# Kernel optimization log

Measured on AMD Instinct MI355X. Metric: run time of the kernel, lower is better.

Reference implementation:

```python
import jax, jax.numpy as jnp
from jax import lax
import numpy as np

D_MODEL = 1024
BATCH = 4
SEQ = 4096
DEPTH = 4
DEC_BATCH = 8
DEC_SEQ = 8192

N_EVEN = (DEPTH + 1) // 2
N_ODD = DEPTH // 2
NORM_EPS = 1e-6
CHUNK = 64
Q_BLOCK = 128

GLA_HEADS = 4
GLA_DK = D_MODEL // 8
GLA_DV = D_MODEL // 4
GLA_LR = 16
GLA_GATE_NORM = 16.0
GLA_K_TOT = GLA_HEADS * GLA_DK
GLA_V_TOT = GLA_HEADS * GLA_DV

POOL_GROUPS = 4
POOL_WINDOWS = (2, 4, 8, 16)
POOL_DG = D_MODEL // 8
POOL_W = POOL_GROUPS * POOL_DG

MLA_HEADS = 8
MLA_NOPE = D_MODEL // 16
MLA_ROPE = D_MODEL // 32
MLA_DV = D_MODEL // 16
MLA_Q_LORA = 3 * D_MODEL // 8
MLA_KV_LORA = D_MODEL // 4
MLA_W = MLA_HEADS * MLA_DV
ROPE_THETA = 10000.0

ML_HEADS = 4
ML_DH = D_MODEL // 8
ML_W = ML_HEADS * ML_DH

E_SPLITS = (GLA_K_TOT, GLA_K_TOT, GLA_V_TOT, GLA_V_TOT, 2 * GLA_LR, POOL_W, POOL_W)
E_COLS = sum(E_SPLITS)
E_OUT = GLA_V_TOT + POOL_W
O_SPLITS = (MLA_Q_LORA, MLA_KV_LORA, MLA_ROPE, MLA_W, ML_W, ML_W, ML_W, ML_W, 4 * ML_HEADS, ML_W)
O_COLS = sum(O_SPLITS)
O_OUT = MLA_W + ML_W


F32 = jnp.float32


def rmsnorm(x, g):
    xf = x.astype(F32)
    y = xf * lax.rsqrt(jnp.mean(xf * xf, axis=-1, keepdims=True) + NORM_EPS) * g.astype(F32)
    return y.astype(x.dtype)


def head_rmsnorm(o, g):
    y = o * lax.rsqrt(jnp.mean(o * o, axis=-1, keepdims=True) + NORM_EPS) * g.astype(F32)
    B, H, S, d = y.shape
    return y.transpose(0, 2, 1, 3).reshape(B, S, H * d)


def split_cols(z, sizes):
    idx = [int(i) for i in np.cumsum(sizes)[:-1]]
    return jnp.split(z, idx, axis=-1)


def to_heads(t, n_heads):
    B, S, _ = t.shape
    return t.reshape(B, S, n_heads, -1).transpose(0, 2, 1, 3)


def flip_seq(t):
    return jnp.flip(t, axis=2)


def chunk_first(t):
    B, H, S = t.shape[:3]
    t = t.reshape(B, H, S // CHUNK, CHUNK, *t.shape[3:])
    return jnp.moveaxis(t, 2, 0)


def chunk_last(t):
    t = jnp.moveaxis(t, 0, 2)
    B, H, N, L = t.shape[:4]
    return t.reshape(B, H, N * L, *t.shape[4:])


def gla_scan(q, k, v, log_a, inclusive):
    B, H, S, dk = q.shape
    dv = v.shape[-1]
    mask = jnp.tril(jnp.ones((CHUNK, CHUNK), bool), 0 if inclusive else -1)

    def step(state, inp):
        qc, kc, vc, ac = inp
        b = jnp.cumsum(ac, axis=-2)
        b_last = b[..., -1:, :]
        qe = qc * jnp.exp(b)
        a = jnp.einsum('bhid,bhjd->bhij', qe, kc * jnp.exp(-b))
        a = jnp.where(mask, a, 0.0)
        o = jnp.einsum('bhij,bhjv->bhiv', a, vc) + jnp.einsum('bhid,bhdv->bhiv', qe, state)
        state = (jnp.exp(b_last)[..., 0, :, None] * state
                 + jnp.einsum('bhjd,bhjv->bhdv', kc * jnp.exp(b_last - b), vc))
        return state, o

    init = jnp.zeros((B, H, dk, dv), F32)
    _, o = lax.scan(step, init, (chunk_first(q), chunk_first(k), chunk_first(v), chunk_first(log_a)))
    return chunk_last(o)


def mlstm_scan(q, k, v, log_i, log_f, inclusive):
    B, H, S, dk = q.shape
    dv = v.shape[-1]
    mask = jnp.tril(jnp.ones((CHUNK, CHUNK), bool), 0 if inclusive else -1)

    def step(carry, inp):
        C, n, m = carry
        qc, kc, vc, li, lf = inp
        b = jnp.cumsum(lf, axis=-1)
        g = b[..., -1]
        d = jnp.where(mask, b[..., :, None] - b[..., None, :] + li[..., None, :], -jnp.inf)
        inter = b + m[..., None]
        m_t = jnp.maximum(inter, jnp.max(d, axis=-1))
        s = jnp.einsum('bhid,bhjd->bhij', qc, kc) * jnp.exp(d - m_t[..., None])
        e = jnp.exp(inter - m_t)
        num = jnp.einsum('bhij,bhjv->bhiv', s, vc) + e[..., None] * jnp.einsum('bhid,bhdv->bhiv', qc, C)
        den = jnp.sum(s, axis=-1) + e * jnp.einsum('bhid,bhd->bhi', qc, n)
        h = num / jnp.maximum(jnp.abs(den), jnp.exp(-m_t))[..., None]
        lw = g[..., None] - b + li
        m_new = jnp.maximum(g + m, jnp.max(lw, axis=-1))
        wk = jnp.exp(lw - m_new[..., None])
        decay = jnp.exp(g + m - m_new)
        C = decay[..., None, None] * C + jnp.einsum('bhj,bhjd,bhjv->bhdv', wk, kc, vc)
        n = decay[..., None] * n + jnp.einsum('bhj,bhjd->bhd', wk, kc)
        return (C, n, m_new), h

    init = (jnp.zeros((B, H, dk, dv), F32), jnp.zeros((B, H, dk), F32), jnp.zeros((B, H), F32))
    _, h = lax.scan(step, init, (chunk_first(q), chunk_first(k), chunk_first(v),
                                 chunk_first(log_i), chunk_first(log_f)))
    return chunk_last(h)


def multiscale_pool(u, pool_w, pool_scale):
    B, S, _ = u.shape
    ug = u.astype(F32).reshape(B, S, POOL_GROUPS, POOL_DG)
    cs = jnp.concatenate([jnp.zeros_like(ug[:, :1]), jnp.cumsum(ug, axis=1)], axis=1)
    pos = jnp.arange(S)
    outs = []
    for gi, w in enumerate(POOL_WINDOWS):
        lo = jnp.clip(pos - w // 2, 0, S)
        hi = jnp.clip(pos + w // 2, 0, S)
        csg = cs[:, :, gi]
        win_sum = jnp.take(csg, hi, axis=1) - jnp.take(csg, lo, axis=1)
        cnt = (hi - lo).astype(F32)[None, :, None]
        outs.append(win_sum / cnt - ug[:, :, gi])
    pooled = jnp.stack(outs, axis=2)
    mixed = jnp.einsum('bsgc,gcd->bsgd', pooled, pool_w.astype(F32)).reshape(B, S, POOL_W)
    return mixed * pool_scale.astype(F32)


def rope_tables(S):
    inv = ROPE_THETA ** (-jnp.arange(0, MLA_ROPE, 2, dtype=F32) / MLA_ROPE)
    ang = jnp.arange(S, dtype=F32)[:, None] * inv[None, :]
    return jnp.cos(ang), jnp.sin(ang)


def apply_rope(x, cos, sin):
    xf = x.astype(F32)
    x1, x2 = jnp.split(xf, 2, axis=-1)
    return jnp.concatenate([x1 * cos - x2 * sin, x2 * cos + x1 * sin], axis=-1).astype(x.dtype)


def mla_attention(q_nope, q_rope, k_nope, k_rope, v):
    B, S, H, _ = q_nope.shape
    scale = (MLA_NOPE + MLA_ROPE) ** -0.5
    nb = S // Q_BLOCK

    def blocks(t):
        return jnp.moveaxis(t.reshape(B, nb, Q_BLOCK, *t.shape[2:]), 1, 0)

    def attend(qs):
        qn, qr = qs
        s = (jnp.einsum('bqhd,bkhd->bhqk', qn, k_nope, preferred_element_type=F32)
             + jnp.einsum('bqhr,bkr->bhqk', qr, k_rope, preferred_element_type=F32)) * scale
        p = jax.nn.softmax(s, axis=-1)
        return jnp.einsum('bhqk,bkhd->bqhd', p.astype(v.dtype), v)

    o = lax.map(attend, (blocks(q_nope), blocks(q_rope)))
    return jnp.moveaxis(o, 0, 1).reshape(B, S, H * MLA_DV)


def even_layer(h, w_in, a_up, a_bias, gla_norm_g, pool_w, pool_scale, w_out):
    B, S, _ = h.shape
    z = h @ w_in
    q, k, v, gla_gate, a_lr, pool_u, pool_gate = split_cols(z, E_SPLITS)
    q = to_heads(q, GLA_HEADS).astype(F32) * GLA_DK ** -0.5
    k = to_heads(k, GLA_HEADS).astype(F32)
    v = to_heads(v, GLA_HEADS).astype(F32)
    lr_f, lr_b = jnp.split(a_lr, 2, axis=-1)
    log_a_f = jax.nn.log_sigmoid((lr_f @ a_up[0] + a_bias[0]).astype(F32)) / GLA_GATE_NORM
    log_a_b = jax.nn.log_sigmoid((lr_b @ a_up[1] + a_bias[1]).astype(F32)) / GLA_GATE_NORM
    log_a_f = to_heads(log_a_f, GLA_HEADS)
    log_a_b = to_heads(log_a_b, GLA_HEADS)
    o = (gla_scan(q, k, v, log_a_f, True)
         + flip_seq(gla_scan(flip_seq(q), flip_seq(k), flip_seq(v), flip_seq(log_a_b), False)))
    gla_out = head_rmsnorm(o, gla_norm_g).astype(h.dtype) * jax.nn.silu(gla_gate)
    pool_out = multiscale_pool(pool_u, pool_w, pool_scale).astype(h.dtype) * jax.nn.silu(pool_gate)
    return jnp.concatenate([gla_out, pool_out], axis=-1) @ w_out


def odd_layer(h, cos, sin, w_in, q_norm_g, q_up, kv_norm_g, kv_up, if_bias, ml_norm_g, w_out):
    B, S, _ = h.shape
    z = h @ w_in
    cq, ckv, k_rope, mla_gate, mq, mk, mv, mo, mif, ml_gate = split_cols(z, O_SPLITS)
    qh = (rmsnorm(cq, q_norm_g) @ q_up).reshape(B, S, MLA_HEADS, MLA_NOPE + MLA_ROPE)
    q_nope, q_rope = qh[..., :MLA_NOPE], qh[..., MLA_NOPE:]
    kvh = (rmsnorm(ckv, kv_norm_g) @ kv_up).reshape(B, S, MLA_HEADS, MLA_NOPE + MLA_DV)
    k_nope, v_mla = kvh[..., :MLA_NOPE], kvh[..., MLA_NOPE:]
    q_rope = apply_rope(q_rope, cos[:, None, :], sin[:, None, :])
    k_rope = apply_rope(k_rope, cos, sin)
    mla_out = mla_attention(q_nope, q_rope, k_nope, k_rope, v_mla) * jax.nn.silu(mla_gate)
    q = to_heads(mq, ML_HEADS).astype(F32)
    k = to_heads(mk, ML_HEADS).astype(F32) * ML_DH ** -0.5
    v = to_heads(mv, ML_HEADS).astype(F32)
    gates = (mif.astype(F32) + if_bias.astype(F32)).reshape(B, S, 4, ML_HEADS).transpose(2, 0, 3, 1)
    li_f, li_b = gates[0], gates[1]
    lf_f, lf_b = jax.nn.log_sigmoid(gates[2]), jax.nn.log_sigmoid(gates[3])
    hm = (mlstm_scan(q, k, v, li_f, lf_f, True)
          + flip_seq(mlstm_scan(flip_seq(q), flip_seq(k), flip_seq(v), flip_seq(li_b), flip_seq(lf_b), False)))
    ml_out = head_rmsnorm(hm, ml_norm_g) * jax.nn.sigmoid(mo.astype(F32))
    ml_out = ml_out.astype(h.dtype) * jax.nn.silu(ml_gate)
    return jnp.concatenate([mla_out.astype(h.dtype), ml_out], axis=-1) @ w_out


def trunk(x, norm_g, final_norm_g, e_w_in, e_gla_a_up, e_gla_a_bias, e_gla_norm_g, e_pool_w,
          e_pool_scale, e_w_out, o_w_in, o_q_norm_g, o_q_up, o_kv_norm_g, o_kv_up, o_if_bias,
          o_mlstm_norm_g, o_w_out):
    S = x.shape[1]
    cos, sin = rope_tables(S)
    for layer in range(DEPTH):
        h = rmsnorm(x, norm_g[layer])
        i = layer // 2
        if layer % 2 == 0:
            y = even_layer(h, e_w_in[i], e_gla_a_up[i], e_gla_a_bias[i], e_gla_norm_g[i],
                           e_pool_w[i], e_pool_scale[i], e_w_out[i])
        else:
            y = odd_layer(h, cos, sin, o_w_in[i], o_q_norm_g[i], o_q_up[i], o_kv_norm_g[i], o_kv_up[i],
                          o_if_bias[i], o_mlstm_norm_g[i], o_w_out[i])
        x = x + y.astype(x.dtype)
    return rmsnorm(x, final_norm_g)


def setup_inputs(seed: int = 0) -> dict:
    key = jax.random.key(seed)
    ks = jax.random.split(key, 24)
# ... rest of the reference not shown
```

## Files before the change

### kernel.hip

```cpp
#include <hip/hip_runtime.h>
#include <hip/hip_cooperative_groups.h>
#include <cstdio>
namespace cg = cooperative_groups;

#ifndef SINGLE_LAUNCH
#define SINGLE_LAUNCH 1
#endif
#ifndef PHMASK
#define PHMASK 0xFFFF
#endif
#define PH_ON(b) ((PHMASK >> (b)) & 1)
#ifndef PROBE_GEMM
#define PROBE_GEMM 0
#endif
#ifndef PROBE_ATTN
#define PROBE_ATTN 0
#endif
#ifndef PROBE_CHAIN
#define PROBE_CHAIN 0
#endif
#ifndef PROBE_A
#define PROBE_A 0
#endif
#ifndef PROBE_B
// ... 290 lines not shown
        const f32x4 p1 = *(const f32x4*)(ssq + (size_t)(m0 + tid) * 8 + 4);
        const float sv = (p0[0] + p0[1]) + (p0[2] + p0[3]) + (p1[0] + p1[1]) + (p1[2] + p1[3]);
        sR[tid] = rsqrtf(sv * (1.f / 1024.f) + EPS);
      }
    }
    G_LOAD(ra0, rb0, 0)
    if (nk > 1) G_LOAD(ra1, rb1, 1)
    G_STORE(ra0, rb0, 0)
    __syncthreads();
    for (int kt = 0; kt < nk; kt += 2) {
      if (kt + 2 < nk) G_LOAD(ra0, rb0, kt + 2)
      G_COMPUTE(0)
      if (kt + 1 < nk) G_STORE(ra1, rb1, 1)
      __syncthreads();
      if (kt + 1 < nk) {
        if (kt + 3 < nk) G_LOAD(ra1, rb1, kt + 3)
        G_COMPUTE(1)
        if (kt + 2 < nk) G_STORE(ra0, rb0, 0)
        __syncthreads();
      }
    }
    if constexpr (AMODE == 2) {
#pragma unroll
      for (int i = 0; i < 2; ++i) {
        float sv = ss[i];
        sv += sxor(sv, 1, lane); sv += sxor(sv, 2, lane);
        if ((tid & 3) == 0) sR[(tid >> 2) + 64 * i] = rsqrtf(sv / (float)K + EPS);
      }
      __syncthreads();
    }
    if constexpr (Epi::staged) {
      bf16_t* sT = sbase;
      const float esc = epi.scale();
      const bool tr = epi.transposed(n0);
      if (tr) {
#pragma unroll
        for (int mi = 0; mi < 4; ++mi) {
          const int row = wm * 64 + mi * 16 + 4 * g;
          const float r0 = sR[row] * esc, r1 = sR[row + 1] * esc, r2 = sR[row + 2] * esc, r3 = sR[row + 3] * esc;
#pragma unroll
          for (int ni = 0; ni < NI; ++ni) {
            uint2 o;
            o.x = pk2bf(acc[mi][ni][0] * r0, acc[mi][ni][1] * r1);
            o.y = pk2bf(acc[mi][ni][2] * r2, acc[mi][ni][3] * r3);
            *(uint2*)(sT + (wn * (16 * NI) + ni * 16 + c) * 136 + row) = o;
          }
        }
      } else {
#pragma unroll
        for (int mi = 0; mi < 4; ++mi) {
          const int row = wm * 64 + mi * 16 + 4 * g;
          const float r0 = sR[row] * esc, r1 = sR[row + 1] * esc, r2 = sR[row + 2] * esc, r3 = sR[row + 3] * esc;
#pragma unroll
          for (int ni = 0; ni < NI; ++ni) {
            bf16_t* d = sT + row * (BN + 8) + wn * (16 * NI) + ni * 16 + c;
            d[0] = f2bf(acc[mi][ni][0] * r0);
            d[BN + 8] = f2bf(acc[mi][ni][1] * r1);
            d[2 * (BN + 8)] = f2bf(acc[mi][ni][2] * r2);
            d[3 * (BN + 8)] = f2bf(acc[mi][ni][3] * r3);
          }
        }
      }
      epi.template direct<NI>(m0, n0, wm, wn, g, c, acc, sR);
      __syncthreads();
      if (tr) {
#pragma unroll 4
        for (int i = 0; i < 2 * NI; ++i) {
          const int id = tid + 256 * i;
          const int col = id >> 4, rc = id & 15;
          bf16x8 v = *(const bf16x8*)(sT + col * 136 + 8 * rc);
          epi.store_t(m0 + 8 * rc, n0 + col, v);
        }
      } else {
#pragma unroll 4
        for (int i = 0; i < 2 * NI; ++i) {
          const int id = tid + 256 * i;
          const int row = id / (4 * NI), cc = id % (4 * NI);
          const bf16_t* sp = sT + row * (BN + 8) + 8 * cc;
          bf16x8 v = *(const bf16x8*)sp;
          epi.store_n(m0 + row, n0 + 8 * cc, v, sp);
        }
      }
    } else {
      epi(m0, n0, wm, wn, g, c, acc, sR);
    }
  }
#undef G_LOAD
#undef G_STORE
#undef G_COMPUTE
}

__device__ __forceinline__ void rope_cs(int pos, int i, float& co, float& si) {
  float inv = exp2f(-(float)i * (13.287712379549449f / 16.f));
  float ang = (float)pos * inv;
  float n = rintf(ang * 0.15915494309189535f);
  float r = fmaf(-n, 6.28125f, ang);
  r = fmaf(-n, 0.0019353071795864769f, r);
  float rf = r * 0.15915494309189535f;
  si = __builtin_amdgcn_sinf(rf);
  co = __builtin_amdgcn_cosf(rf);
}

__device__ __forceinline__ void rope_chunk(int pos, int i0, bf16x8 x1, bf16x8 x2, bf16x8& o1, bf16x8& o2) {
#pragma unroll
  for (int e = 0; e < 8; ++e) {
    float co, si;
    rope_cs(pos, i0 + e, co, si);
    float a = bf2f((bf16_t)x1[e]), b = bf2f((bf16_t)x2[e]);
    o1[e] = (short)f2bf(a * co - b * si);
    o2[e] = (short)f2bf(b * co + a * si);
  }
}

struct EpiEvenIn {
  static constexpr bool staged = true;
  bf16_t *Qb, *Kt, *VtE, *Gb, *LRb, *PUb, *PGb;
  __device__ float scale() const { return 1.f; }
  __device__ bool transposed(int n0) const { return n0 >= 512 && n0 < 2048; }
  template <int NI> __device__ void direct(int m0, int n0, int wm, int wn, int g, int c, f32x4 (&acc)[4][NI], const float* sR) const {}
  __device__ void store_t(int tok8, int col, bf16x8 v) const {
    if (col < 1024) *(bf16x8*)(Kt + (size_t)(col - 512) * T_TOK + tok8) = v;
    else *(bf16x8*)(VtE + (size_t)(col - 1024) * T_TOK + tok8) = v;
  }
  __device__ void store_n(int tok, int col, bf16x8 v, const bf16_t* sp) const {
    bf16_t* d;
    if (col < 512) d = Qb + (size_t)tok * 512 + col;
    else if (col < 3072) d = Gb + (size_t)tok * 1024 + (col - 2048);
    else if (col < 3104) d = LRb + (size_t)tok * 32 + (col - 3072);
    else if (col < 3616) d = PUb + (size_t)tok * 512 + (col - 3104);
    else if (col < 4128) d = PGb + (size_t)tok * 512 + (col - 3616);
    else return;
    *(bf16x8*)d = v;
  }
};

struct EpiOddIn {
  static constexpr bool staged = true;
  bf16_t *CQb, *CKVb, *KRb, *MGb, *MQb, *MKb, *MKt, *MVt, *MOb, *MLGb;
  float* MIF;
  __device__ float scale() const { return 1.f; }
  __device__ bool transposed(int n0) const { return n0 < 1024; }
  template <int NI> __device__ void direct(int m0, int n0, int wm, int wn, int g, int c, f32x4 (&acc)[4][NI], const float* sR) const {
    if (n0 == 4096 && wn == 1) {
#pragma unroll
      for (int mi = 0; mi < 4; ++mi)
#pragma unroll
        for (int j = 0; j < 4; ++j) {
          const int row = wm * 64 + mi * 16 + 4 * g + j;
          MIF[(size_t)(m0 + row) * 16 + c] = acc[mi][2][j] * sR[row];
        }
    }
  }
  __device__ void store_t(int tok8, int col, bf16x8 v) const {
    if (col < 512) *(bf16x8*)(MVt + (size_t)col * T_TOK + tok8) = v;
    else *(bf16x8*)(MKt + (size_t)(col - 512) * T_TOK + tok8) = v;
  }
  __device__ void store_n(int tok, int col, bf16x8 v, const bf16_t* sp) const {
    bf16_t* d;
    if (col < 1408) d = CQb + (size_t)tok * 384 + (col - 1024);
    else if (col < 1664) d = CKVb + (size_t)tok * 256 + (col - 1408);
    else if (col < 2176) d = MGb + (size_t)tok * 512 + (col - 1664);
    else if (col < 2688) d = MQb + (size_t)tok * 512 + (col - 2176);
    else if (col < 3200) d = MKb + (size_t)tok * 512 + (col - 2688);
    else if (col < 3712) d = MOb + (size_t)tok * 512 + (col - 3200);
    else if (col < 4224) d = MLGb + (size_t)tok * 512 + (col - 3712);
    else if (col < 4240) {
      bf16x8 x2 = *(const bf16x8*)(sp + 16);
      bf16x8 o1, o2;
      rope_chunk(seq_pos(tok), col - 4224, v, x2, o1, o2);
      *(bf16x8*)(KRb + (size_t)tok * 32 + (col - 4224)) = o1;
      *(bf16x8*)(KRb + (size_t)tok * 32 + 16 + (col - 4224)) = o2;
      return;
    } else return;
    *(bf16x8*)d = v;
  }
};

struct EpiQUp {
  static constexpr bool staged = true;
  bf16_t* Qa;
  __device__ float scale() const { return 0.10206207261596575f * 1.4426950408889634f; }
  __device__ bool transposed(int n0) const { return false; }
  template <int NI> __device__ void direct(int m0, int n0, int wm, int wn, int g, int c, f32x4 (&acc)[4][NI], const float* sR) const {}
  __device__ void store_t(int tok8, int col, bf16x8 v) const {}
  __device__ void store_n(int tok, int col, bf16x8 v, const bf16_t* sp) const {
    if (col < 512) {
      *(bf16x8*)(Qa + (size_t)tok * 768 + (col >> 6) * 96 + (col & 63)) = v;
    } else {
      const int r = col - 512, head = r >> 5, rr = r & 31;
      if (rr < 16) {
        bf16x8 x2 = *(const bf16x8*)(sp + 16);
        bf16x8 o1, o2;
        rope_chunk(seq_pos(tok), rr, v, x2, o1, o2);
        *(bf16x8*)(Qa + (size_t)tok * 768 + head * 96 + 64 + rr) = o1;
        *(bf16x8*)(Qa + (size_t)tok * 768 + head * 96 + 80 + rr) = o2;
      }
    }
  }
};

struct EpiKVUp {
  static constexpr bool staged = true;
  bf16_t *KNb, *VtA;
  __device__ float scale() const { return 1.f; }
  __device__ bool transposed(int n0) const { return n0 >= 512; }
  template <int NI> __device__ void direct(int m0, int n0, int wm, int wn, int g, int c, f32x4 (&acc)[4][NI], const float* sR) const {}
  __device__ void store_t(int tok8, int col, bf16x8 v) const { *(bf16x8*)(VtA + (size_t)(col - 512) * T_TOK + tok8) = v; }
  __device__ void store_n(int tok, int col, bf16x8 v, const bf16_t* sp) const { *(bf16x8*)(KNb + (size_t)tok * 512 + col) = v; }
};

struct EpiOut {
  static constexpr bool staged = false;
  const float *xa, *xb;
  float* out;
  bool dry;
  bf16_t* hb;
  float* ssq;
  __device__ void operator()(int m0, int n0, int wm, int wn, int g, int c, f32x4 (&acc)[4][8], const float* sR) const {
    const int lane = g * 16 + c;
#pragma unroll
    for (int mi = 0; mi < 4; ++mi) {
      const int tok = m0 + wm * 64 + mi * 16 + 4 * g;
      float rs[4] = {0.f, 0.f, 0.f, 0.f};
#pragma unroll
      for (int ni = 0; ni < 8; ++ni) {
        __builtin_amdgcn_sched_barrier(0);
        const int col = n0 + wn * 128 + ni * 16 + c;
#pragma unroll
        for (int j = 0; j < 4; ++j) {
          const float xn = xrow(xa, xb, tok + j)[col] + acc[mi][ni][j];
          rs[j] += xn * xn;
          if (!dry) {
            out[(long)(tok + j) * DM + col] = xn;
            if (hb) hb[(long)(tok + j) * DM + col] = f2bf(xn);
          }
        }
      }
      __builtin_amdgcn_sched_barrier(0);
#pragma unroll
      for (int j = 0; j < 4; ++j) {
        float v = rs[j];
        v += sxor(v, 1, lane); v += sxor(v, 2, lane); v += sxor(v, 4, lane); v += sxor(v, 8, lane);
        if (c == 0 && !dry) ssq[(size_t)(tok + j) * 8 + (n0 >> 8) * 2 + wn] = v;
      }
    }
  }
};

__device__ __forceinline__ float scan16(float v, int c, int lane) {
  float t;
  t = bperm(lane - 1, v); if (c >= 1) v += t;
  t = bperm(lane - 2, v); if (c >= 2) v += t;
  t = bperm(lane - 4, v); if (c >= 4) v += t;
  t = bperm(lane - 8, v); if (c >= 8) v += t;
  return v;
}

__device__ __forceinline__ float logsig_fast(float x) { return fminf(x, 0.f) - __logf(1.f + __expf(-fabsf(x))); }

__device__ void gla_intra_item(const Params& p, int li, int item, char* smem, bool dry = false) {
  const int tid = otid(), lane = tid & 63, w = tid >> 6, c = lane & 15, g = lane >> 4;
  const int ci = item >> 2, h = item & 3;
  const int tokc = ci * 64;
  const float qscale = 0.08838834764831845f;
  bf16_t* sQe = (bf16_t*)smem;
  bf16_t* sKd = sQe + 64 * 136;
  bf16_t* sA = sKd + 64 * 136;
  us4 q4[2][4];
  bf16_t kk[2][4][4];
#pragma unroll
  for (int dt = 0; dt < 2; ++dt)
#pragma unroll
    for (int tt = 0; tt < 4; ++tt) {
      q4[dt][tt] = *(const us4*)(p.Qb + (size_t)(tokc + 16 * tt + c) * 512 + h * 128 + 32 * w + 16 * dt + 4 * g);
#pragma unroll
      for (int j = 0; j < 4; ++j)
        kk[dt][tt][j] = p.Kt[(size_t)(h * 128 + 32 * w + 16 * dt + 4 * g + j) * T_TOK + tokc + 16 * tt + c];
    }
  __syncthreads();
#pragma unroll
  for (int dir = 0; dir < 2; ++dir) {
    bf16_t* QEd = (dir || dry) ? p.QEb : p.Qb;
    bf16_t* KdTd = (dir || dry) ? p.KdTb : p.Kt;
    bf16x8 aup[2];
    float bias[2][4];
#pragma unroll
    for (int dt = 0; dt < 2; ++dt) {
      aup[dt] = zero8();
      if (g < 2) aup[dt] = *(const bf16x8*)(p.AupT + ((size_t)(li * 2 + dir) * 512 + h * 128 + 32 * w + 16 * dt + c) * 32 + 8 * g);
#pragma unroll
      for (int j = 0; j < 4; ++j) bias[dt][j] = p.e_a_bias[(li * 2 + dir) * 512 + h * 128 + 32 * w + 16 * dt + 4 * g + j];
    }
    f32x4 la[2][4];
#pragma unroll
    for (int tt = 0; tt < 4; ++tt) {
      bf16x8 lrf = zero8();
      if (g < 2) lrf = *(const bf16x8*)(p.LRb + (size_t)(tokc + 16 * tt + c) * 32 + dir * 16 + 8 * g);
#pragma unroll
      for (int dt = 0; dt < 2; ++dt) la[dt][tt] = mfma16(aup[dt], lrf, zero4());
    }
#pragma unroll
    for (int dt = 0; dt < 2; ++dt)
#pragma unroll
      for (int tt = 0; tt < 4; ++tt)
#pragma unroll
        for (int j = 0; j < 4; ++j) la[dt][tt][j] = logsig_fast(la[dt][tt][j] + bias[dt][j]) * (1.f / 16.f);
    f32x4 P[2][4];
    float tot[2][4];
#pragma unroll
    for (int dt = 0; dt < 2; ++dt)
#pragma unroll
      for (int j = 0; j < 4; ++j) {
        float carry = 0.f;
#pragma unroll
        for (int tt = 0; tt < 4; ++tt) {
          float v = scan16(la[dt][tt][j], c, lane) + carry;
          P[dt][tt][j] = v;
          carry = bperm(lane | 15, v);
        }
        tot[dt][j] = carry;
      }
#pragma unroll
    for (int dt = 0; dt < 2; ++dt)
#pragma unroll
      for (int tt = 0; tt < 4; ++tt) {
        us4 qo, ko;
#pragma unroll
        for (int j = 0; j < 4; ++j) {
          const float b = (dir == 0) ? P[dt][tt][j] : (tot[dt][j] - P[dt][tt][j] + la[dt][tt][j]);
// ... 357 lines not shown
#pragma unroll
      for (int j = 0; j < 4; ++j) sCt[(16 * vt + 4 * g + j) * 136 + 32 * w + 16 * dt + c] = f2bf(C[vt][dt][j]);
  bf16x8 vfw[2][2];
#pragma unroll
  for (int k2 = 0; k2 < 2; ++k2) {
    float wv[8];
#pragma unroll
    for (int e = 0; e < 4; ++e) { wv[e] = r.wk[k2][0][e]; wv[4 + e] = r.wk[k2][1][e]; }
#pragma unroll
    for (int e = 0; e < 8; ++e) vfw[0][k2][e] = (short)f2bf(bf2f((bf16_t)r.vf[k2][e]) * wv[e]);
#pragma unroll
    for (int e = 0; e < 8; ++e) vfw[1][k2][e] = (c == 0) ? (short)f2bf(wv[e]) : (short)0;
  }
  lds_barrier();
  f32x4 o2[2];
  o2[0] = zero4(); o2[1] = zero4();
#pragma unroll
  for (int ks = 0; ks < 4; ++ks)
#pragma unroll
    for (int vt = 0; vt < 2; ++vt) {
      bf16x8 cf = *(const bf16x8*)(sCt + (16 * vt + c) * 136 + 32 * ks + 8 * g);
      o2[vt] = mfma16(r.aq[ks], cf, o2[vt]);
    }
#pragma unroll
  for (int dt = 0; dt < 2; ++dt)
#pragma unroll
    for (int vt = 0; vt < 2; ++vt) {
      f32x4 a = C[vt][dt] * r.dec;
#pragma unroll
      for (int k2 = 0; k2 < 2; ++k2) a = mfma16(vfw[vt][k2], r.kf[dt][k2], a);
      C[vt][dt] = a;
    }
#pragma unroll
  for (int j = 0; j < 4; ++j) {
    const float e = r.ebi[j];
    float den = e * o2[1][j];
    den = bperm(lane & 48, den) + r.deni[j];
    const float inv = 1.f / fmaxf(fabsf(den), 1.f);
    const float hv = (bf2f((bf16_t)numi[j]) + e * o2[0][j]) * inv;
    if (!dry) NUMI[(size_t)(tokc + 16 * w + 4 * g + j) * 512 + h * 128 + sl * 16 + c] = f2bf(hv);
  }
}

__device__ void ml_chain_item(const Params& p, int li, int item, char* smem, bool dry = false) {
  const int tid = otid(), lane = tid & 63, w = tid >> 6, c = lane & 15, g = lane >> 4;
  const int xr = item >> 3;
  const int pair = (item & 7) + 8 * (xr >> 3), sl = xr & 7;
  const int s = pair < 32 ? 4 + (pair >> 2) : ((pair - 32) >> 2);
  const int h = pair & 3;
  const int tok0 = s < 4 ? s * 4096 : T_P + (s - 4) * 8192;
  const int len = s < 4 ? 4096 : 8192;
  const int N = len / 64;
  bf16_t* sCt0 = (bf16_t*)smem;
  bf16_t* sCt1 = sCt0 + 32 * 136;
  f32x4 Cf[2][2], Cb[2][2];
#pragma unroll
  for (int a = 0; a < 2; ++a)
#pragma unroll
    for (int b = 0; b < 2; ++b) { Cf[a][b] = zero4(); Cb[a][b] = zero4(); }
  MlRegs rf, rb;
  __syncthreads();
  ml_chain_load<0>(p, h, sl, tok0, w, c, g, rf);
  for (int step = 0; step < N; ++step) {
    const int tf = tok0 + step * 64, tb = tok0 + (N - 1 - step) * 64;
    ml_chain_load<1>(p, h, sl, tb, w, c, g, rb);
    ml_chain_compute<0>(p, h, sl, tf, lane, w, c, g, rf, Cf, sCt0, dry);
    if (step + 1 < N) ml_chain_load<0>(p, h, sl, tf + 64, w, c, g, rf);
    ml_chain_compute<1>(p, h, sl, tb, lane, w, c, g, rb, Cb, sCt1, dry);
  }
}

#define ATTN_GLOAD(KT)                                                                              \
  {                                                                                                 \
    const long kb = tok0 + (KT) * 64;                                                               \
    rk0 = *(const bf16x8*)(p.KNb + (kb + (tid >> 3)) * 512 + head * 64 + 8 * (tid & 7));            \
    rk1 = *(const bf16x8*)(p.KNb + (kb + 32 + (tid >> 3)) * 512 + head * 64 + 8 * (tid & 7));       \
    rkr = *(const bf16x8*)(p.KRb + (kb + (tid >> 2)) * 32 + 8 * (tid & 3));                          \
    rv0 = *(const bf16x8*)(p.VtA + (long)(head * 64 + (tid >> 3)) * T_TOK + kb + 8 * (tid & 7));     \
    rv1 = *(const bf16x8*)(p.VtA + (long)(head * 64 + 32 + (tid >> 3)) * T_TOK + kb + 8 * (tid & 7)); \
  }
__device__ void attn_item(const Params& p, int item, char* smem, bool dry = false) {
  const int tid = otid(), lane = tid & 63, w = tid >> 6, c = lane & 15, g = lane >> 4;
  int s, head, qb;
  if (item < 2048) { s = 4 + item / 256; int rem = item % 256; head = rem / 32; qb = rem % 32; }
  else { int it = item - 2048; s = it / 128; int rem = it % 128; head = rem / 16; qb = rem % 16; }
  const int tok0 = s < 4 ? s * 4096 : T_P + (s - 4) * 8192;
  const int len = s < 4 ? 4096 : 8192;
  const int nkv = len / 64;
  bf16_t* sK = (bf16_t*)smem;
  bf16_t* sVt = sK + 64 * 104;
  const int qrow0 = tok0 + qb * 256 + 64 * w;
  bf16_t* sQr = sVt + 64 * 72;
  bf16x8 qf[4][2];
#pragma unroll
  for (int nt = 0; nt < 4; ++nt) {
#pragma unroll
    for (int ks = 0; ks < 2; ++ks)
      qf[nt][ks] = *(const bf16x8*)(p.Qa + (long)(qrow0 + 16 * nt + c) * 768 + head * 96 + 32 * ks + 8 * g);
    bf16x8 qr = *(const bf16x8*)(p.Qa + (long)(qrow0 + 16 * nt + c) * 768 + head * 96 + 64 + 8 * g);
    *(bf16x8*)(sQr + ((w * 4 + nt) * 64 + lane) * 8) = qr;
  }
  f32x4 ot[4][4];
#pragma unroll
  for (int vt = 0; vt < 4; ++vt)
#pragma unroll
    for (int nt = 0; nt < 4; ++nt) ot[vt][nt] = zero4();
  float mrun[4] = {-1e30f, -1e30f, -1e30f, -1e30f}, lrun[4] = {0.f, 0.f, 0.f, 0.f};
  bf16x8 rk0, rk1, rkr, rv0, rv1;
  ATTN_GLOAD(0)
  for (int kt = 0; kt < nkv; ++kt) {
    __syncthreads();
    *(bf16x8*)(sK + (tid >> 3) * 104 + 8 * (tid & 7)) = rk0;
    *(bf16x8*)(sK + (32 + (tid >> 3)) * 104 + 8 * (tid & 7)) = rk1;
    *(bf16x8*)(sK + (tid >> 2) * 104 + 64 + 8 * (tid & 3)) = rkr;
    *(bf16x8*)(sVt + (tid >> 3) * 72 + 8 * (tid & 7)) = rv0;
    *(bf16x8*)(sVt + (32 + (tid >> 3)) * 72 + 8 * (tid & 7)) = rv1;
    __syncthreads();
    if (kt + 1 < nkv) ATTN_GLOAD(kt + 1)
#pragma unroll 1
    for (int half = 0; half < 2; ++half) {
      f32x4 st[2][4];
#pragma unroll
      for (int k4 = 0; k4 < 2; ++k4)
#pragma unroll
        for (int nt = 0; nt < 4; ++nt) st[k4][nt] = zero4();
#pragma unroll
      for (int ks = 0; ks < 2; ++ks)
#pragma unroll
        for (int k4 = 0; k4 < 2; ++k4) {
          bf16x8 kf = *(const bf16x8*)(sK + (32 * half + 16 * k4 + c) * 104 + 32 * ks + 8 * g);
#pragma unroll
          for (int nt = 0; nt < 4; ++nt) st[k4][nt] = mfma16(kf, qf[nt][ks], st[k4][nt]);
        }
      {
        bf16x8 kr0 = *(const bf16x8*)(sK + (32 * half + c) * 104 + 64 + 8 * g);
        bf16x8 kr1 = *(const bf16x8*)(sK + (32 * half + 16 + c) * 104 + 64 + 8 * g);
#pragma unroll
        for (int nt = 0; nt < 4; ++nt) {
          bf16x8 qr = *(const bf16x8*)(sQr + ((w * 4 + nt) * 64 + lane) * 8);
          st[0][nt] = mfma16(kr0, qr, st[0][nt]);
          st[1][nt] = mfma16(kr1, qr, st[1][nt]);
        }
      }
      __builtin_amdgcn_sched_barrier(0);
      bf16x8 pb[4];
#pragma unroll
      for (int nt = 0; nt < 4; ++nt) {
        float mx = -1e30f;
#pragma unroll
        for (int k4 = 0; k4 < 2; ++k4)
#pragma unroll
          for (int j = 0; j < 4; ++j) mx = fmaxf(mx, st[k4][nt][j]);
        mx = fmaxf(mx, sxor(mx, 16, lane));
        mx = fmaxf(mx, sxor(mx, 32, lane));
        const float mn = fmaxf(mrun[nt], mx);
        const float alpha = __builtin_amdgcn_exp2f(mrun[nt] - mn);
        mrun[nt] = mn;
        float psum = 0.f;
#pragma unroll
        for (int k4 = 0; k4 < 2; ++k4)
#pragma unroll
          for (int j = 0; j < 4; ++j) {
            float pv = __builtin_amdgcn_exp2f(st[k4][nt][j] - mn);
            st[k4][nt][j] = pv;
            psum += pv;
          }
        lrun[nt] = lrun[nt] * alpha + psum;
#pragma unroll
// ... 94 lines not shown
__device__ void phase_final(const Params& p, bool dry = false) {
  const int tid_ = otid(); const int lane = tid_ & 63, w = tid_ >> 6;
  for (int tok = blockIdx.x * 4 + w; tok < T_TOK; tok += gridDim.x * 4) {
    float* xp = p.out + (long)tok * DM;
    float4 v[4];
    float ss = 0.f;
#pragma unroll
    for (int i = 0; i < 4; ++i) {
      v[i] = *(const float4*)(xp + 4 * lane + 256 * i);
      ss += v[i].x * v[i].x + v[i].y * v[i].y + v[i].z * v[i].z + v[i].w * v[i].w;
    }
#pragma unroll
    for (int d = 1; d < 64; d <<= 1) ss += sxor(ss, d, lane);
    const float rs = rsqrtf(ss * (1.f / 1024.f) + EPS);
#pragma unroll
    for (int i = 0; i < 4; ++i) {
      float4 gq = *(const float4*)(p.final_norm_g + 4 * lane + 256 * i);
      float4 o;
      o.x = v[i].x * rs * gq.x; o.y = v[i].y * rs * gq.y; o.z = v[i].z * rs * gq.z; o.w = v[i].w * rs * gq.w;
      if (!dry) *(float4*)(xp + 4 * lane + 256 * i) = o;
    }
  }
}

__device__ void run_phase(const Params& p, int ph, char* smem) {
  if (ph == 0) { if (PH_ON(0)) phase_prep(p); return; }
  if (ph == NPHASE - 1) { if (PROBE_B) phase_final(p, true); if (PH_ON(11)) phase_final(p); return; }
  const int q = ph - 1;
  const int layer = (q < 5) ? 0 : (q < 12) ? 1 : (q < 17) ? 2 : 3;
  const int sub = (q < 5) ? q : (q < 12) ? q - 5 : (q < 17) ? q - 12 : q - 17;
  const int li = layer >> 1;
  const float* xa = (layer == 0) ? p.x_prompt : p.out;
  const float* xb = (layer == 0) ? p.x_sample : p.out + (long)T_P * DM;
  if ((layer & 1) == 0) {
    if (sub == 0) {
      EpiEvenIn e{p.Qb, p.Kt, p.VtE, p.Gb, p.LRb, p.PUb, p.PGb};
      if (PH_ON(1)) gemm_phase<3, 8>(T_TOK / 128, NE_PAD / 256, DM, p.WinE + (long)li * NE_PAD * DM, p.SSQ, nullptr, p.TMP, DM, DM, p.TMP, DM, e, smem);
    } else if (sub == 1) {
#if PROBE_A
      for (int item = blockIdx.x; item < 5120; item += gridDim.x) gla_intra_item(p, li, item, smem, true);
#endif
#if PROBE_B
      for (int item = blockIdx.x; item < 5120; item += gridDim.x) pool_item(p, li, item, smem, true);
#endif
      for (int item = blockIdx.x; item < 5120 + 5120; item += gridDim.x) {
        if (item < 5120) { if (PH_ON(2)) gla_intra_item(p, li, item, smem); }
        else { if (PH_ON(3)) pool_item(p, li, item - 5120, smem); }
      }
    } else if (sub == 2) {
      for (int rep = PROBE_CHAIN ? 0 : 1; rep < 2; ++rep)
      for (int item = blockIdx.x; item < 384; item += gridDim.x)
        if (PH_ON(2)) gla_chain_item(p, li, item, smem, rep == 0);
    } else if (sub == 3) {
      if (PROBE_B) phase_gla_combine(p, li, true);
      if (PH_ON(4)) phase_gla_combine(p, li);
    } else {
      EpiOut e{xa, xb, p.out, false, p.NUMIf, p.SSQ};
      if (PH_ON(5)) gemm_phase<1, 8>(T_TOK / 128, DM / 256, 1536, p.WoutE + (long)li * DM * 1536, nullptr, nullptr, p.Gb, 1024, 1024, p.PGb, 512, e, smem);
    }
  } else {
    if (sub == 0) {
      EpiOddIn e{p.CQb, p.CKVb, p.KRb, p.MGb, p.MQb, p.MKb, p.MKt, p.MVt, p.MOb, p.MLGb, p.MIF};
      if (PH_ON(6)) gemm_phase<3, 8>(T_TOK / 128, NO_PAD / 256, DM, p.WinO + (long)li * NO_PAD * DM, p.SSQ, nullptr, p.NUMIf, DM, DM, p.NUMIf, DM, e, smem);
    } else if (sub == 1) {
      for (int rep = 0; rep < 1 + PROBE_A; ++rep)
      for (int item = blockIdx.x; item < 5120; item += gridDim.x)
        if (PH_ON(8)) ml_intra_item(p, li, item, smem);
    } else if (sub == 2) {
      for (int rep = PROBE_MLCHAIN ? 0 : 1; rep < 2; ++rep)
      for (int item = blockIdx.x; item < 384; item += gridDim.x)
        if (PH_ON(8)) ml_chain_item(p, li, item, smem, rep == 0);
    } else if (sub == 3) {
      if (PROBE_B) phase_ml_combine(p, li, true);
      if (PH_ON(10)) phase_ml_combine(p, li);
    } else if (sub == 4) {
      EpiQUp eq{p.Qa};
      if (PH_ON(7)) gemm_phase<2, 4>(T_TOK / 128, 768 / 128, 384, p.QupT + (long)li * 768 * 384, nullptr, nullptr, p.CQb, 384, 384, p.CQb, 384, eq, smem);
      EpiKVUp ek{p.KNb, p.VtA};
      if (PH_ON(7)) gemm_phase<2, 4>(T_TOK / 128, 1024 / 128, 256, p.KVupT + (long)li * 1024 * 256, nullptr, nullptr, p.CKVb, 256, 256, p.CKVb, 256, ek, smem);
    } else if (sub == 5) {
      __shared__ int s_item;
      for (;;) {
        __syncthreads();
        if (threadIdx.x == 0) s_item = atomicAdd(p.counters + li, 1);
        __syncthreads();
        const int item = s_item;
        if (item >= 2560) break;
        if (PH_ON(9)) attn_item(p, item, smem);
      }
    } else {
      EpiOut e{xa, xb, p.out, false, (layer == 3) ? nullptr : p.TMP, p.SSQ};
      if (PH_ON(5)) gemm_phase<1, 8>(T_TOK / 128, DM / 256, 1024, p.WoutO + (long)li * DM * 1024, nullptr, nullptr, p.MGb, 512, 512, p.MLGb, 512, e, smem);
    }
  }
}

__global__ void __launch_bounds__(256, 2) mega_kernel(Params p) {
  extern __shared__ __attribute__((aligned(16))) char smem[];
  cg::grid_group grid = cg::this_grid();
  __shared__ uint4 xb_words;
  if (threadIdx.x == 0) xb_words = make_uint4(0u, 0u, 0u, 0u);
  __syncthreads();
  XcdBarrier xb = xcd_barrier_post(p.bar, (volatile LAS unsigned*)&xb_words);
  for (int ph = p.ph_lo; ph < p.ph_hi; ++ph) {
    if (ph > p.ph_lo) {
      if (ph == p.ph_lo + 1) grid.sync();
      else xcd_barrier(xb);
    }
    run_phase(p, ph, smem);
  }
}

extern "C" void kernel_launch(void* const* d_in, const int* in_sizes, int n_in, void* d_out, int out_size, void* d_ws,
                              size_t ws_size, hipStream_t stream) {
  static int grid_blocks = 0;
  if (!grid_blocks) {
    int dev = 0, cus = 0, per_cu = 0;
    hipGetDevice(&dev);
    hipDeviceGetAttribute(&cus, hipDeviceAttributeMultiprocessorCount, dev);
    hipFuncSetAttribute((const void*)mega_kernel, hipFuncAttributeMaxDynamicSharedMemorySize, LDS_BYTES);
    hipOccupancyMaxActiveBlocksPerMultiprocessor(&per_cu, (const void*)mega_kernel, 256, LDS_BYTES);
    if (per_cu < 1) per_cu = 1;
    if (per_cu > 2) per_cu = 2;
    grid_blocks = cus * per_cu;
    fprintf(stderr, "kernel_launch: cus %d per_cu %d grid %d ws %zu\n", cus, per_cu, grid_blocks, ws_size);
  }
  Params p{};
  const float** pin = (const float**)&p;
  for (int i = 0; i < 19; ++i) pin[i] = (const float*)d_in[i];
  p.out = (float*)d_out;
  char* ws = (char*)d_ws;
  size_t off = 0;
  auto take = [&](size_t bytes) { char* r = ws + off; off += (bytes + 255) & ~(size_t)255; return r; };
  p.WinE = (bf16_t*)take((size_t)2 * NE_PAD * DM * 2);
  p.WinO = (bf16_t*)take((size_t)2 * NO_PAD * DM * 2);
  p.WoutE = (bf16_t*)take((size_t)2 * DM * 1536 * 2);
  p.WoutO = (bf16_t*)take((size_t)2 * DM * 1024 * 2);
  p.QupT = (bf16_t*)take((size_t)2 * 768 * 384 * 2);
  p.KVupT = (bf16_t*)take((size_t)2 * 1024 * 256 * 2);
  p.PoolWT = (bf16_t*)take((size_t)2 * 4 * 128 * 128 * 2);
  p.AupT = (bf16_t*)take((size_t)2 * 2 * 512 * 32 * 2);
  p.counters = (int*)take(256);
  p.bar = (unsigned*)take((size_t)XCD_BAR_WORDS * 4);
  p.SSQ = (float*)take((size_t)T_TOK * 8 * 4);
  const size_t act0 = off;
  const size_t T = T_TOK;
  p.Gb = (bf16_t*)take(T * 1024 * 2);
  p.PGb = (bf16_t*)take(T * 512 * 2);
  p.Qb = (bf16_t*)take(T * 512 * 2);
  p.Kt = (bf16_t*)take(T * 512 * 2);
  p.QEb = (bf16_t*)take(T * 512 * 2);
  p.KdTb = (bf16_t*)take(T * 512 * 2);
  p.EB = (float*)take((size_t)2 * 1280 * 512 * 4);
  p.VtE = (bf16_t*)take(T * 1024 * 2);
  p.LRb = (bf16_t*)take(T * 32 * 2);
  p.PUb = (bf16_t*)take(T * 512 * 2);
  p.TMP = (bf16_t*)take(T * 1024 * 2);
  const size_t even_end = off;
  off = act0;
  p.MGb = (bf16_t*)take(T * 512 * 2);
  p.MLGb = (bf16_t*)take(T * 512 * 2);
  p.CQb = (bf16_t*)take(T * 384 * 2);
  p.CKVb = (bf16_t*)take(T * 256 * 2);
  p.KRb = (bf16_t*)take(T * 32 * 2);
  const size_t r2 = off;
  p.MQb = (bf16_t*)take(T * 512 * 2);
  p.MKb = (bf16_t*)take(T * 512 * 2);
  p.MKt = (bf16_t*)take(T * 512 * 2);
  p.MVt = (bf16_t*)take(T * 512 * 2);
  p.MOb = (bf16_t*)take(T * 512 * 2);
  p.NUMIf = (bf16_t*)take(T * 512 * 2);
// ... 34 lines not shown
```

Before: 17.24 ms.

## Stage output-GEMM epilogue through LDS and shard attention work queue per XCD

The residual-add output GEMM epilogue now stages accumulators through shared memory in two halves, so each wave writes full coalesced float4 rows of the output and bf16 copy and reduces the per-row sum of squares across the whole 256-wide tile. This replaces scattered scalar stores. The attention phase splits its single atomic work counter into eight per-XCD counters, with items remapped so each XCD handles its own set of (sequence, head) pairs, aiming for better L2 locality of K/V. The risks are that the counters array must now hold eight entries per layer, the SSQ indexing layout changes from two slots per tile to one, and per-XCD queues may load-balance worse.

Measured after the change: 16.65 ms. 1.04x faster.

```diff
diff --git a/kernel.hip b/kernel.hip
--- a/kernel.hip
+++ b/kernel.hip
@@ -396,7 +396,43 @@
         }
       }
     } else {
-      epi(m0, n0, wm, wn, g, c, acc, sR);
+      float* sF = (float*)smem;
+#pragma unroll 1
+      for (int half = 0; half < 2; ++half) {
+        if (half) __syncthreads();
+        if (wm == half) {
+#pragma unroll
+          for (int mi = 0; mi < 4; ++mi)
+#pragma unroll
+            for (int ni = 0; ni < NI; ++ni)
+#pragma unroll
+              for (int j = 0; j < 4; ++j) sF[(mi * 16 + 4 * g + j) * 260 + wn * (16 * NI) + ni * 16 + c] = acc[mi][ni][j];
+        }
+        __syncthreads();
+#pragma unroll 4
+        for (int i = 0; i < 16; ++i) {
+          const int row = w * 16 + i;
+          const int tok = m0 + half * 64 + row;
+          const int col = n0 + 4 * lane;
+          const f32x4 a = *(const f32x4*)(sF + row * 260 + 4 * lane);
+          const f32x4 xo = *(const f32x4*)(xrow(epi.xa, epi.xb, tok) + col);
+          f32x4 xn;
+          xn[0] = xo[0] + a[0]; xn[1] = xo[1] + a[1]; xn[2] = xo[2] + a[2]; xn[3] = xo[3] + a[3];
+          float sv = xn[0] * xn[0] + xn[1] * xn[1] + xn[2] * xn[2] + xn[3] * xn[3];
+#pragma unroll
+          for (int d = 1; d < 64; d <<= 1) sv += sxor(sv, d, lane);
+          if (!epi.dry) {
+            *(f32x4*)(epi.out + (size_t)tok * DM + col) = xn;
+            if (epi.hb) {
+              uint2 o;
+              o.x = pk2bf(xn[0], xn[1]);
+              o.y = pk2bf(xn[2], xn[3]);
+              *(uint2*)(epi.hb + (size_t)tok * DM + col) = o;
+            }
+            if (lane == 0) epi.ssq[(size_t)tok * 8 + (n0 >> 8)] = sv;
+          }
+        }
+      }
     }
   }
 #undef G_LOAD
@@ -530,35 +566,6 @@
   bool dry;
   bf16_t* hb;
   float* ssq;
-  __device__ void operator()(int m0, int n0, int wm, int wn, int g, int c, f32x4 (&acc)[4][8], const float* sR) const {
-    const int lane = g * 16 + c;
-#pragma unroll
-    for (int mi = 0; mi < 4; ++mi) {
-      const int tok = m0 + wm * 64 + mi * 16 + 4 * g;
-      float rs[4] = {0.f, 0.f, 0.f, 0.f};
-#pragma unroll
-      for (int ni = 0; ni < 8; ++ni) {
-        __builtin_amdgcn_sched_barrier(0);
-        const int col = n0 + wn * 128 + ni * 16 + c;
-#pragma unroll
-        for (int j = 0; j < 4; ++j) {
-          const float xn = xrow(xa, xb, tok + j)[col] + acc[mi][ni][j];
-          rs[j] += xn * xn;
-          if (!dry) {
-            out[(long)(tok + j) * DM + col] = xn;
-            if (hb) hb[(long)(tok + j) * DM + col] = f2bf(xn);
-          }
-        }
-      }
-      __builtin_amdgcn_sched_barrier(0);
-#pragma unroll
-      for (int j = 0; j < 4; ++j) {
-        float v = rs[j];
-        v += sxor(v, 1, lane); v += sxor(v, 2, lane); v += sxor(v, 4, lane); v += sxor(v, 8, lane);
-        if (c == 0 && !dry) ssq[(size_t)(tok + j) * 8 + (n0 >> 8) * 2 + wn] = v;
-      }
-    }
-  }
 };
 
 __device__ __forceinline__ float scan16(float v, int c, int lane) {
@@ -1082,8 +1089,11 @@
 __device__ void attn_item(const Params& p, int item, char* smem, bool dry = false) {
   const int tid = otid(), lane = tid & 63, w = tid >> 6, c = lane & 15, g = lane >> 4;
   int s, head, qb;
-  if (item < 2048) { s = 4 + item / 256; int rem = item % 256; head = rem / 32; qb = rem % 32; }
-  else { int it = item - 2048; s = it / 128; int rem = it % 128; head = rem / 16; qb = rem % 16; }
+  {
+    const int x = item / 320, t = item % 320;
+    if (t < 256) { const int pair = x + 8 * (t >> 5); qb = t & 31; s = 4 + (pair >> 3); head = pair & 7; }
+    else { const int t2 = t - 256; const int pair = x + 8 * (t2 >> 4); qb = t2 & 15; s = pair >> 3; head = pair & 7; }
+  }
   const int tok0 = s < 4 ? s * 4096 : T_P + (s - 4) * 8192;
   const int len = s < 4 ? 4096 : 8192;
   const int nkv = len / 64;
@@ -1344,11 +1354,11 @@
       __shared__ int s_item;
       for (;;) {
         __syncthreads();
-        if (threadIdx.x == 0) s_item = atomicAdd(p.counters + li, 1);
+        if (threadIdx.x == 0) s_item = atomicAdd(p.counters + li * 8 + (blockIdx.x & 7), 1);
         __syncthreads();
         const int item = s_item;
-        if (item >= 2560) break;
-        if (PH_ON(9)) attn_item(p, item, smem);
+        if (item >= 320) break;
+        if (PH_ON(9)) attn_item(p, (blockIdx.x & 7) * 320 + item, smem);
       }
     } else {
       EpiOut e{xa, xb, p.out, false, (layer == 3) ? nullptr : p.TMP, p.SSQ};
```
